# Kernel tuning notes

Hardware: AMD Instinct MI355X
Metric: run time of the kernel (lower is better)

## Reference

```python
import math
import jax
import jax.numpy as jnp
from jax import lax

D_MODEL = 1024
BATCH = 32
SEQ = 256
DEPTH = 2
DEC_BATCH = 2
DEC_SEQ = 1024
PAST_LEN = 512

GRID_W = 64
D_FF = 2816
N_MOD = 9
NORM_EPS = 1e-6
CHUNK = 128
D_SSM = 256
SSM_HEADS = 4
SSM_HEAD_DIM = 64
SSM_STATE = 128
SSM_GROUPS = 2
SSM_CONV = 3
SSM_CONV_CH = D_SSM + 2 * SSM_GROUPS * SSM_STATE
SSM_IN = D_SSM + SSM_CONV_CH + 2 * SSM_HEADS
D_HY = 256
HY_ORDER = 2
HY_CONV = 3
HY_BANDS = 16
HY_EMB = 1 + 2 * HY_BANDS
HY_HIDDEN = 64
HY_FAST_DECAY = 0.3
HY_SLOW_DECAY = 1.5
HY_TARGET = 1e-2
HY_IN = (HY_ORDER + 1) * D_HY
HY_FILT = 2 * HY_ORDER * D_HY
D_RET = 256
RET_HEADS = 4
RET_HEAD_DIM = 64
RET_IN = 4 * D_RET
ATT_HEADS = 4
ATT_KV_HEADS = 2
HEAD_DIM = 64
D_ATT = ATT_HEADS * HEAD_DIM
ATT_IN = D_ATT + 2 * ATT_KV_HEADS * HEAD_DIM
WINDOW = 128
ATT_BLOCK = 128
ROPE_BASE = 10000.0

D_MIX = D_SSM + D_HY + D_RET + D_ATT
D_IN = SSM_IN + HY_IN + RET_IN + ATT_IN


def rmsnorm(x, w):
    xf = x.astype(jnp.float32)
    y = xf * lax.rsqrt(jnp.mean(xf * xf, axis=-1, keepdims=True) + NORM_EPS)
    return y.astype(x.dtype) * w


def modulate(x, shift, scale):
    return x * (1 + scale) + shift


def swiglu(h, w_in, w_out):
    gate, up = jnp.split(h @ w_in, 2, axis=-1)
    return (jax.nn.silu(gate) * up) @ w_out


def centred_conv(x, w, b):
    k, l = w.shape[0], x.shape[1]
    half = k // 2
    xp = jnp.pad(x, ((0, 0), (half, half), (0, 0)))
    out = xp[:, 0:l] * w[0]
    for i in range(1, k):
        out = out + xp[:, i:i + l] * w[i]
    return out + b


def chunked_scan(q, k, v, log_a, s0):
    f32 = jnp.float32
    b, l, h, n = q.shape
    p = v.shape[-1]
    nc = l // CHUNK
    qc = q.astype(f32).reshape(b, nc, CHUNK, h, n)
    kc = k.astype(f32).reshape(b, nc, CHUNK, h, n)
    vc = v.astype(f32).reshape(b, nc, CHUNK, h, p)
    cum = jnp.cumsum(log_a.astype(f32).reshape(b, nc, CHUNK, h), axis=2)
    mask = jnp.tril(jnp.ones((CHUNK, CHUNK), dtype=bool))[None, None, :, :, None]
    seg = cum[:, :, :, None, :] - cum[:, :, None, :, :]
    decay = jnp.exp(jnp.where(mask, seg, -jnp.inf))
    scores = jnp.einsum('bcihn,bcjhn->bcijh', qc, kc) * decay
    y_intra = jnp.einsum('bcijh,bcjhp->bcihp', scores, vc)
    tail = jnp.exp(cum[:, :, -1:, :] - cum)
    inc = jnp.einsum('bcjhn,bcjh,bcjhp->bchnp', kc, tail, vc)
    chunk_decay = jnp.exp(cum[:, :, -1, :])

    def step(s, inp):
        d, dinc = inp
        return d[..., None, None] * s + dinc, s

    s_final, s_prev = lax.scan(step, s0.astype(f32), (jnp.moveaxis(chunk_decay, 1, 0), jnp.moveaxis(inc, 1, 0)))
    s_prev = jnp.moveaxis(s_prev, 0, 1)
    y_inter = jnp.einsum('bcihn,bcih,bchnp->bcihp', qc, jnp.exp(cum), s_prev)
    y = (y_intra + y_inter).reshape(b, l, h, p).astype(v.dtype)
    return y, s_final


def bidir_scan(q, k_f, k_b, v, la_f, la_b, s0):
    y_f, s_f = chunked_scan(q, k_f, v, la_f, s0[:, 0])
    fl = lambda a: jnp.flip(a, axis=1)
    y_b, s_b = chunked_scan(fl(q), fl(k_b), fl(v), fl(la_b), s0[:, 1])
    return y_f + fl(y_b), jnp.stack([s_f, s_b], axis=1)


def ssd_mixer(u, conv_w, conv_b, dt_bias, a_log, d_skip, norm_w, s0):
    b, l, _ = u.shape
    z = u[..., :D_SSM]
    xbc = jax.nn.silu(centred_conv(u[..., D_SSM:D_SSM + SSM_CONV_CH], conv_w, conv_b))
    dt_raw = u[..., D_SSM + SSM_CONV_CH:].reshape(b, l, 2, SSM_HEADS)
    xs = xbc[..., :D_SSM].reshape(b, l, SSM_HEADS, SSM_HEAD_DIM)
    gs = SSM_GROUPS * SSM_STATE
    rep = SSM_HEADS // SSM_GROUPS
    bm = jnp.repeat(xbc[..., D_SSM:D_SSM + gs].reshape(b, l, SSM_GROUPS, SSM_STATE), rep, axis=2)
    cm = jnp.repeat(xbc[..., D_SSM + gs:].reshape(b, l, SSM_GROUPS, SSM_STATE), rep, axis=2)
    dt = jax.nn.softplus(dt_raw.astype(jnp.float32) + dt_bias.astype(jnp.float32))
    log_a = dt * (-jnp.exp(a_log.astype(jnp.float32)))
    k_f = bm * dt[:, :, 0, :, None]
    k_b = bm * dt[:, :, 1, :, None]
    y, s = bidir_scan(cm, k_f, k_b, xs, log_a[:, :, 0], log_a[:, :, 1], s0)
    y = (y + d_skip[:, None] * xs).reshape(b, l, D_SSM)
    return rmsnorm(y * jax.nn.silu(z), norm_w), s


def hyena_filters(l, w1, b1, w2, b2, w3, freq):
    f32 = jnp.float32
    pos = jnp.arange(l, dtype=f32)
    t = pos / (l - 1)
    bands = jnp.linspace(1e-4, HY_BANDS - 1, HY_BANDS, dtype=f32)
    ang = (2.0 * math.pi / l) * pos[:, None] * bands[None, :]
    feats = jnp.concatenate([t[:, None], jnp.cos(ang), -jnp.sin(ang)], axis=-1)
    fr = freq.astype(f32)
    h = jnp.sin(fr * (feats @ w1.astype(f32) + b1.astype(f32)))
    h = jnp.sin(fr * (h @ w2.astype(f32) + b2.astype(f32)))
    h = (h @ w3.astype(f32)).reshape(l, 2, HY_ORDER, D_HY)
    max_decay = math.log(HY_TARGET) / HY_FAST_DECAY
    min_decay = math.log(HY_TARGET) / HY_SLOW_DECAY
    deltas = jnp.abs(jnp.linspace(min_decay, max_decay, D_HY, dtype=f32))
    h = h * jnp.exp(-t[:, None] * deltas[None, :])[:, None, None, :]
    h_fwd, h_bwd = h[:, 0], h[:, 1]
    return jnp.concatenate([h_fwd, jnp.zeros((1, HY_ORDER, D_HY), f32), h_bwd[:0:-1]], axis=0)


def fft_long_conv(z, kern, d_bias):
    l = z.shape[1]
    zf = z.astype(jnp.float32)
    zk = jnp.fft.rfft(zf, n=2 * l, axis=1)
    kk = jnp.fft.rfft(kern, axis=0)
    y = jnp.fft.irfft(zk * kk[None], n=2 * l, axis=1)[:, :l]
    return (y + zf * d_bias.astype(jnp.float32)).astype(z.dtype)


def hyena_mixer(u, conv_w, conv_b, w1, b1, w2, b2, w3, freq, d_bias):
    l = u.shape[1]
    uc = centred_conv(u, conv_w, conv_b)
    v, x1, x2 = jnp.split(uc, 3, axis=-1)
    kern = hyena_filters(l, w1, b1, w2, b2, w3, freq)
    z = x1 * fft_long_conv(v, kern[:, 0], d_bias[0])
    z = x2 * fft_long_conv(z, kern[:, 1], d_bias[1])
    return z


def retention_mixer(u, decay_logit, gn_w, s0):
    b, l, _ = u.shape
    q, k, v, g = jnp.split(u, 4, axis=-1)
    hs = lambda a: a.reshape(b, l, RET_HEADS, RET_HEAD_DIM)
    q, k, v = hs(q), hs(k) * RET_HEAD_DIM ** -0.5, hs(v)
    log_g = jax.nn.log_sigmoid(decay_logit.astype(jnp.float32))
    la_f = jnp.broadcast_to(log_g[0], (b, l, RET_HEADS))
    la_b = jnp.broadcast_to(log_g[1], (b, l, RET_HEADS))
    y, s = bidir_scan(q, k, k, v, la_f, la_b, s0)
    yf = y.astype(jnp.float32)
    mu = jnp.mean(yf, axis=-1, keepdims=True)
    var = jnp.mean(jnp.square(yf - mu), axis=-1, keepdims=True)
    yn = ((yf - mu) * lax.rsqrt(var + NORM_EPS)).reshape(b, l, D_RET).astype(u.dtype) * gn_w
    return yn * jax.nn.silu(g), s


def axial_rope(x):
    l = x.shape[1]
    n_rows = l // GRID_W
    rows = jnp.repeat(jnp.arange(n_rows, dtype=jnp.float32), GRID_W)
    cols = jnp.tile(jnp.arange(GRID_W, dtype=jnp.float32), n_rows)
    nf = HEAD_DIM // 4
    inv = ROPE_BASE ** (-jnp.arange(nf, dtype=jnp.float32) / nf)

    def rot(xh, pos):
        ang = pos[:, None] * inv[None, :]
        c = jnp.cos(ang)[None, :, None, :]
        s = jnp.sin(ang)[None, :, None, :]
        x1 = xh[..., :nf].astype(jnp.float32)
        x2 = xh[..., nf:].astype(jnp.float32)
        return jnp.concatenate([x1 * c - x2 * s, x1 * s + x2 * c], axis=-1)

    half = HEAD_DIM // 2
    return jnp.concatenate([rot(x[..., :half], rows), rot(x[..., half:], cols)], axis=-1).astype(x.dtype)


def context_attention(q, k, v, sink):
    b, l = q.shape[:2]
    g = ATT_HEADS // ATT_KV_HEADS
    nb = l // ATT_BLOCK
    qb = q.reshape(b, nb, ATT_BLOCK, ATT_KV_HEADS, g, HEAD_DIM)
    sink_l = sink.astype(jnp.float32).reshape(ATT_KV_HEADS, g)[None, :, :, None, None]
    scale = HEAD_DIM ** -0.5

    def block(i):
        qi = lax.dynamic_index_in_dim(qb, i, axis=1, keepdims=False)
        s = jnp.einsum('bqkgd,bskd->bkgqs', qi, k).astype(jnp.float32) * scale
        s = jnp.concatenate([jnp.broadcast_to(sink_l, s.shape[:-1] + (1,)), s], axis=-1)
        p = jax.nn.softmax(s, axis=-1)[..., 1:].astype(v.dtype)
        return jnp.einsum('bkgqs,bskd->bqkgd', p, v)

    o = lax.map(block, jnp.arange(nb))
    return jnp.moveaxis(o, 0, 1).reshape(b, l, D_ATT)


def latent_attention(q, k, v, ck, cv, sink):
    b, l = q.shape[:2]
# ... rest of the reference not shown
```

## Files before the change

kernel.hip:

```cpp
#include <hip/hip_runtime.h>
#include <hip/hip_cooperative_groups.h>
#include <cstdio>
#include <cstdint>
namespace cg = cooperative_groups;

#ifndef MK_EN
#define MK_EN 0xFFFF
#endif
#define EN(b) ((MK_EN >> (b)) & 1)
#ifndef MK_KEEP
#define MK_KEEP 0x3F
#endif
#ifndef MK_REP
#define MK_REP 0
#endif
#define REP(b) ((MK_REP >> (b)) & 1)
#ifndef MK_MULTI
#define MK_MULTI 0
#endif

#define GAS __attribute__((address_space(1)))
#define LAS __attribute__((address_space(3)))
typedef unsigned short bf16;
typedef float f32x4 __attribute__((ext_vector_type(4)));
// ... 212 lines not shown
constexpr int U_Z = 0, U_XBC = 256, U_DT = 1024, U_HY = 1032, U_RET = 1800, U_ATT = 2824;
constexpr float EPS = 1e-6f;
constexpr int NPHASE = 25;

constexpr size_t MiB = 1u << 20;
constexpr size_t WS_CTL = 0, CTL_ZERO_BYTES = 65536;
constexpr int CW_BAR = 4096;
constexpr size_t WS_MOD = 1 * MiB;
constexpr size_t WS_HK = 2 * MiB, HK_LAYER = 6 * MiB, HK1024_OFF = 1310720;
constexpr size_t WS_W = 14 * MiB, W_LAYER = 42 * MiB;
constexpr size_t W_IN0 = 0, W_IN1 = 11 * MiB, W_OUT0 = 22 * MiB, W_OUT1 = 22 * MiB + 5767168, W_MI = 33 * MiB, W_MO = 40 * MiB;
constexpr size_t WS_H = 98 * MiB;
constexpr size_t WS_YMIX = 118 * MiB;
constexpr size_t WS_UA = 138 * MiB;
constexpr size_t WS_XBC = 208 * MiB;
constexpr size_t WS_QK = 238 * MiB;
constexpr size_t WS_YS = 253 * MiB;
constexpr size_t WS_YR = 273 * MiB;
constexpr size_t WS_Z1 = 293 * MiB;
constexpr size_t WS_APC = 303 * MiB;
constexpr size_t WS_APL = 320 * MiB;
constexpr size_t WS_END = 335 * MiB;
constexpr size_t APC_ML = (size_t)8192 * 4 * 2 * 64 * 4, APL_ML = (size_t)2048 * 4 * 7 * 64 * 4;

constexpr size_t O_Y = 0, O_CK = 10485760, O_CV = 12582912, O_SSD = 14680064, O_RET = 18874368;

constexpr int LDS_BYTES = 147456;

struct Args { const float* in[35]; float* out; unsigned char* ws; int ph_lo, ph_hi; };
typedef const __attribute__((address_space(4))) unsigned char* kargp_t;
// ... 168 lines not shown
        for (int h = 0; h < 6; ++h) {
            const float x = bf2f(ur[U_ATT + h * 64 + lane]);
            const float ss = wave_sum(x * x);
            float y = x * rsqrtf(ss * (1.0f / 64.0f) + EPS) * (h < 4 ? qwl : kwl);
            if (h >= 4 && sq < 32) AOUT()[O_CK + ((((size_t)sq * 2 + li) * 256 + pos) * 2 + (h - 4)) * 64 + lane] = y;
            if (sq >= 32) { const float yp = __shfl_xor(y, 16); y = (ri < 16) ? y * cs - yp * sn : yp * sn + y * cs; }
            QK[(size_t)tok * 384 + h * 64 + lane] = y;
        }
        if (sq < 32) {
#pragma unroll
            for (int kv = 0; kv < 2; ++kv) AOUT()[O_CV + ((((size_t)sq * 2 + li) * 256 + pos) * 2 + kv) * 64 + lane] = bf2f(ur[U_ATT + 384 + kv * 64 + lane]);
        }
    }
}

typedef short sbf16x8 __attribute__((ext_vector_type(8)));
typedef float sf32x16 __attribute__((ext_vector_type(16)));
#define SC_MFMA(a, b, c) __builtin_amdgcn_mfma_f32_32x32x16_bf16((a), (b), (c), 0, 0, 0)
template <int N, bool SSD>
__device__ __forceinline__ void cscan_item(int li, int sq, int h, unsigned char* lds, int tid, int lane, int wave) {
    constexpr int RS = N + 8, TS = 72;
    constexpr int O_CQ = 0, O_BK = O_CQ + 64 * RS * 2, O_BKT = O_BK + 64 * RS * 2, O_VT = O_BKT + N * TS * 2, O_VWT = O_VT + 64 * TS * 2, O_ST = O_VWT + 64 * TS * 2,
                  O_YX = O_ST + 64 * RS * 2, O_SC = O_YX + 16384;
    static_assert(O_SC + 4096 <= 131072, "chunk scan LDS");
    constexpr int GR = 2 * (N / 8) + 8, R = (64 * GR) / NTHR;
    static_assert((64 * GR) % NTHR == 0, "chunk loader");
    int L, base; seq_info(sq, L, base);
    const int nch = L >> 6, g = h >> 1;
    const bf16* src = SSD ? (const bf16*)(AWS() + WS_XBC) : (const bf16*)(AWS() + WS_UA);
    const int sstr = SSD ? 768 : DINP;
    const int qoff = SSD ? 512 + g * 128 : U_RET + h * 64, koff = SSD ? 256 + g * 128 : U_RET + 256 + h * 64, voff = SSD ? h * 64 : U_RET + 512 + h * 64;
    float* Yout = (float*)(AWS() + (SSD ? WS_YS : WS_YR));
    float* sc = (float*)(lds + O_SC);
    const int r = lane & 31, hh = lane >> 5;
    float dtb_f = 0.f, dtb_b = 0.f, an_f = 0.f, an_b = 0.f;
    if (SSD) { dtb_f = INP(17)[(li * 2 + 0) * 4 + h]; dtb_b = INP(17)[(li * 2 + 1) * 4 + h]; an_f = -__expf(INP(18)[(li * 2 + 0) * 4 + h]); an_b = -__expf(INP(18)[(li * 2 + 1) * 4 + h]); }
    else { const float d0 = INP(30)[(li * 2 + 0) * 4 + h], d1 = INP(30)[(li * 2 + 1) * 4 + h];
        an_f = -log1pf(__expf(-d0)); an_b = -log1pf(__expf(-d1)); }
    const bool has_state = SSD || wave < 4;
    const int nt = SSD ? (wave & 3) : (wave & 1), pt_s = SSD ? (wave >> 2) : ((wave >> 1) & 1);
    const int it = wave & 1, pt = (wave >> 1) & 1, kh = wave >> 2;
    uint4 pre[R]; float p_raw_f = 0.f, p_raw_b = 0.f;

    for (int pass = 0; pass < 2; ++pass) {
        sf32x16 accS;
        if (has_state) {
            if (sq < 32) {
#pragma unroll
                for (int i = 0; i < 16; ++i) accS[i] = 0.f;
            } else {
                const float* s0 = INP(SSD ? 4 : 5) + ((((size_t)(sq - 32) * 2 + li) * 2 + pass) * 4 + h) * (size_t)(N * 64);
#pragma unroll
                for (int i = 0; i < 16; ++i) accS[i] = s0[(32 * nt + (i & 3) + 8 * (i >> 2) + 4 * hh) * 64 + 32 * pt_s + r];
            }
        }
        auto issue = [&](int c) {
#pragma unroll
            for (int q = 0; q < R; ++q) { const int gi0 = tid + NTHR * q, j = gi0 & 63, gi = gi0 >> 6; const size_t tok = (size_t)base + c * 64 + j;
                const int col = gi < N / 8 ? qoff + 8 * gi : (gi < N / 4 ? koff + 8 * (gi - N / 8) : voff + 8 * (gi - N / 4));
                pre[q] = *(const uint4*)(src + tok * sstr + col); }
            if (SSD && tid < 64) { const bf16* up = (const bf16*)(AWS() + WS_UA) + ((size_t)base + c * 64 + tid) * DINP + U_DT + h; p_raw_f = bf2f(up[0]); p_raw_b = bf2f(up[4]); }
        };
        issue(pass ? nch - 1 : 0);
        for (int cc = 0; cc < nch; ++cc) {
            const int c = pass ? nch - 1 - cc : cc;
            __syncthreads();
            if (wave == 0) {
                float dtf, dtbk, laf, lab;
                if (SSD) { const float xf = p_raw_f + dtb_f, xb = p_raw_b + dtb_b; dtf = xf > 20.f ? xf : log1pf(__expf(xf)); dtbk = xb > 20.f ? xb : log1pf(__expf(xb)); laf = dtf * an_f; lab = dtbk * an_b; }
                else { dtf = 0.125f; dtbk = 0.125f; laf = an_f; lab = an_b; }
                float cf = laf, rc = lab;
#pragma unroll
                for (int o = 1; o < 64; o <<= 1) { const float t1 = __shfl_up(cf, o), t2 = __shfl_down(rc, o); if (lane >= o) cf += t1; if (lane + o < 64) rc += t2; }
                const float cfl = __shfl(cf, 63), rc0 = __shfl(rc, 0);
                sc[lane] = cf; sc[64 + lane] = rc; sc[128 + lane] = dtf; sc[192 + lane] = dtbk;
                sc[256 + lane] = dtf * __expf(cfl - cf); sc[320 + lane] = dtbk * __expf(rc0 - rc);
                sc[384 + lane] = __expf(cf); sc[448 + lane] = __expf(rc);
                if (lane == 0) { sc[512] = __expf(cfl); sc[513] = __expf(rc0); }
            }
            __syncthreads();
            {
                const float* wsc = sc + (pass ? 320 : 256);
#pragma unroll
                for (int q = 0; q < R; ++q) { const int gi0 = tid + NTHR * q, j = gi0 & 63, gi = gi0 >> 6; const uint4 v = pre[q];
                    if (gi < N / 8) { *(uint4*)(lds + O_CQ + (j * RS + 8 * gi) * 2) = v; }
                    else if (gi < N / 4) { const int n0 = 8 * (gi - N / 8);
                        if (pass == 0) *(uint4*)(lds + O_BK + (j * RS + n0) * 2) = v;
                        bf16* bt = (bf16*)(lds + O_BKT) + n0 * TS + j; const unsigned w[4] = {v.x, v.y, v.z, v.w};
#pragma unroll
                        for (int e = 0; e < 4; ++e) { bt[(2 * e) * TS] = (bf16)(w[e] & 0xffffu); bt[(2 * e + 1) * TS] = (bf16)(w[e] >> 16); } }
                    else { const int p0 = 8 * (gi - N / 4); const float wj = wsc[j];
                        bf16* vt = (bf16*)(lds + O_VT) + p0 * TS + j; bf16* vw = (bf16*)(lds + O_VWT) + p0 * TS + j; const unsigned w[4] = {v.x, v.y, v.z, v.w};
#pragma unroll
                        for (int e = 0; e < 4; ++e) { const bf16 lo = (bf16)(w[e] & 0xffffu), hi = (bf16)(w[e] >> 16);
                            if (pass == 0) { vt[(2 * e) * TS] = lo; vt[(2 * e + 1) * TS] = hi; }
                            vw[(2 * e) * TS] = (bf16)f2bf(bf2f(lo) * wj); vw[(2 * e + 1) * TS] = (bf16)f2bf(bf2f(hi) * wj); } }
                }
                if (has_state) { bf16* st = (bf16*)(lds + O_ST) + (32 * pt_s + r) * RS + 32 * nt + 4 * hh;
#pragma unroll
                    for (int gq = 0; gq < 4; ++gq) { u32x2 o; o.x = pk2(accS[4 * gq], accS[4 * gq + 1]); o.y = pk2(accS[4 * gq + 2], accS[4 * gq + 3]); *(u32x2*)(st + 8 * gq) = o; } }
            }
            if (cc + 1 < nch) issue(pass ? c - 1 : c + 1);
            __syncthreads();
            sf32x16 accY, accQ;
#pragma unroll
            for (int i = 0; i < 16; ++i) { accY[i] = 0.f; accQ[i] = 0.f; }
            if (pass == 0) {
                sf32x16 gt;
#pragma unroll
                for (int i = 0; i < 16; ++i) gt[i] = 0.f;
                const unsigned char* ap = lds + O_BK + ((32 * kh + r) * RS + 8 * hh) * 2; const unsigned char* bp = lds + O_CQ + ((32 * it + r) * RS + 8 * hh) * 2;
#pragma unroll
                for (int s2 = 0; s2 < N / 16; ++s2) gt = SC_MFMA(*(const sbf16x8*)(ap + 32 * s2), *(const sbf16x8*)(bp + 32 * s2), gt);
                const float cfi = sc[32 * it + r], rci = sc[64 + 32 * it + r];
                float m[16];
#pragma unroll
                for (int e = 0; e < 16; ++e) { const int jl = (e & 3) + 8 * (e >> 2) + 4 * hh, j = 32 * kh + jl;
                    float f = 0.f;
                    if (kh < it || (kh == it && jl <= r)) f = sc[128 + j] * __expf(cfi - sc[j]);
                    if (kh > it || (kh == it && jl >= r)) f += sc[192 + j] * __expf(rci - sc[64 + j]);
                    m[e] = gt[e] * f; }
                const unsigned char* vp = lds + O_VT + ((32 * pt + r) * TS + 32 * kh + 4 * hh) * 2;
#pragma unroll
                for (int s2 = 0; s2 < 2; ++s2) {
                    u32x4 av; av.x = pk2(m[8 * s2 + 0], m[8 * s2 + 1]); av.y = pk2(m[8 * s2 + 2], m[8 * s2 + 3]); av.z = pk2(m[8 * s2 + 4], m[8 * s2 + 5]); av.w = pk2(m[8 * s2 + 6], m[8 * s2 + 7]);
                    const u32x2 b0 = *(const u32x2*)(vp + (16 * s2) * 2), b1 = *(const u32x2*)(vp + (16 * s2 + 8) * 2);
                    u32x4 bv; bv.x = b0.x; bv.y = b0.y; bv.z = b1.x; bv.w = b1.y;
                    accY = SC_MFMA(__builtin_bit_cast(sbf16x8, av), __builtin_bit_cast(sbf16x8, bv), accY);
                }
            }
            {
                const unsigned char* ap = lds + O_CQ + ((32 * it + r) * RS + (N / 2) * kh + 8 * hh) * 2; const unsigned char* bp = lds + O_ST + ((32 * pt + r) * RS + (N / 2) * kh + 8 * hh) * 2;
#pragma unroll
                for (int s2 = 0; s2 < N / 32; ++s2) accQ = SC_MFMA(*(const sbf16x8*)(ap + 32 * s2), *(const sbf16x8*)(bp + 32 * s2), accQ);
            }
            {
                const float* esc = sc + (pass ? 448 : 384) + 32 * it + 4 * hh;
#pragma unroll
                for (int e = 0; e < 16; ++e) accY[e] += esc[(e & 3) + 8 * (e >> 2)] * accQ[e];
            }
            float* yx = (float*)(lds + O_YX) + (it + 2 * pt) * 1024;
            if (kh == 1) {
#pragma unroll
                for (int e = 0; e < 16; ++e) yx[e * 64 + lane] = accY[e];
            }
            if (has_state) {
                const float dA = sc[512 + pass];
#pragma unroll
                for (int i = 0; i < 16; ++i) accS[i] *= dA;
                const unsigned char* ap = lds + O_BKT + ((32 * nt + r) * TS + 8 * hh) * 2; const unsigned char* bp = lds + O_VWT + ((32 * pt_s + r) * TS + 8 * hh) * 2;
#pragma unroll
                for (int s2 = 0; s2 < 4; ++s2) accS = SC_MFMA(*(const sbf16x8*)(ap + 32 * s2), *(const sbf16x8*)(bp + 32 * s2), accS);
            }
            __syncthreads();
            if (kh == 0) {
                float* yo = Yout + (size_t)pass * TT * 256 + ((size_t)base + c * 64 + 32 * it + 4 * hh) * 256 + h * 64 + 32 * pt + r;
#pragma unroll
                for (int e = 0; e < 16; ++e) yo[(size_t)((e & 3) + 8 * (e >> 2)) * 256] = accY[e] + yx[e * 64 + lane];
            }
        }
        if (has_state && sq < 32) {
            float* so = AOUT() + (SSD ? O_SSD : O_RET) + ((((size_t)sq * 2 + li) * 2 + pass) * 4 + h) * (size_t)(N * 64);
#pragma unroll
            for (int i = 0; i < 16; ++i) so[(32 * nt + (i & 3) + 8 * (i >> 2) + 4 * hh) * 64 + 32 * pt_s + r] = accS[i];
        }
    }
}

__device__ __forceinline__ void attn_item(int li, int sq, int kvh, int qb, int kt, unsigned char* lds, int tid, int lane, int wave) {
    int L, base; seq_info(sq, L, base);
    const bool lat = sq >= 32;
    const float* QK = (const float*)(AWS() + WS_QK); const bf16* U = (const bf16*)(AWS() + WS_UA);
    float* Ks = (float*)lds; float* Vs = Ks + 128 * 64;
    const int kb = qb + kt - 5;
    __syncthreads();
#pragma unroll
    for (int r = 0; r < 4; ++r) { const int e = tid + NTHR * r, j = e >> 4, c4 = (e & 15) * 4;
        f32x4 kq, vq;
        if (lat && kt < 4) { const size_t ci = ((((size_t)(sq - 32) * 2 + li) * 512 + kt * 128 + j) * 2 + kvh) * 64 + c4; kq = *(const f32x4*)(INP(2) + ci); vq = *(const f32x4*)(INP(3) + ci); }
        else { const size_t tok = (size_t)base + (lat ? kb : kt) * 128 + j; kq = *(const f32x4*)(QK + tok * 384 + 256 + kvh * 64 + c4);
// ... 31 lines not shown
    if (khalf == 1) { mg[0] = m; mg[1] = l;
#pragma unroll
        for (int i = 0; i < 16; ++i) *(f32x4*)(mg + 4 + 4 * i) = o[i]; }
    __syncthreads();
    if (khalf == 0) { const float m1 = mg[0], l1 = mg[1]; const float M = fmaxf(m, m1), c0 = __expf(m - M), c1 = __expf(m1 - M);
        mg[0] = M; mg[1] = l * c0 + l1 * c1;
#pragma unroll
        for (int i = 0; i < 16; ++i) { const f32x4 o1 = *(const f32x4*)(mg + 4 + 4 * i); *(f32x4*)(mg + 4 + 4 * i) = o[i] * c0 + o1 * c1; } }
    __syncthreads();
    float* OP = (float*)(AWS() + (lat ? WS_APL : WS_APC)); float* MLp = (float*)(AWS() + (lat ? WS_APL + APL_ML : WS_APC + APC_ML));
    const int NS = lat ? 7 : 2; const size_t tb = lat ? (size_t)(base - TCTX) : (size_t)base;
    for (int pr = wave * 32; pr < wave * 32 + 32; ++pr) { const int qq = pr & 127, hd = kvh * 2 + (pr >> 7);
        const size_t idx = ((tb + qb * 128 + qq) * 4 + hd) * NS + kt; const float* src = (const float*)lds + pr * 68;
        OP[idx * 64 + lane] = src[4 + lane];
        if (lane < 2) MLp[idx * 2 + lane] = src[lane]; }
}

typedef short hbf16x8 __attribute__((ext_vector_type(8)));
typedef float f32x16 __attribute__((ext_vector_type(16)));
constexpr int HY_FIL = 0, HY_Z = 32768, HY_XG = 49152, HY_ZERO = 65536;
template <int ORDER>
__device__ __forceinline__ void hyena_mfma_item(int li, int lat, int cq, int sgp, unsigned char* lds, int tid, int lane, int wave) {
    const int L = lat ? 1024 : 256, T = L >> 5, c0 = cq * 4;
    const float* Hk = (const float*)(AWS() + WS_HK + (size_t)li * HK_LAYER + (lat ? HK1024_OFF : 0)) + (size_t)ORDER * (2 * L - 1) * 256 + c0;
    const bf16* U = (const bf16*)(AWS() + WS_UA); bf16* Z1T = (bf16*)(AWS() + WS_Z1);
    const float* cw = INP(21) + li * 3 * 768; const float* cb = INP(22) + li * 768;
    bf16* FIL = (bf16*)(lds + HY_FIL); bf16* Zs = (bf16*)(lds + HY_Z); bf16* XG = (bf16*)(lds + HY_XG);
    __syncthreads();
    for (int lam = tid; lam < 2 * L - 1; lam += NTHR) {
        const f32x4 f = *(const f32x4*)(Hk + (size_t)lam * 256); const int x = 2 * L - 2 - lam;
// ... 226 lines not shown
                pg8::EpiSwiglu E{(bf16*)(AWS() + WS_UA), DFF};
                if (EN(2)) pg8::gemm_phase<pg8::EpiSwiglu, pg8::StaticOrder, true, true>((LAS unsigned char*)lds, g, S, E, tid);
            } else if (k == 2 || k == 8 || k == 11) {
                const bool mix = (k == 8);
                pg8::Gemm g{(const bf16*)(AWS() + (mix ? WS_YMIX : WS_UA)), (const bf16*)(wl + (mix ? W_MO : (k == 2 ? W_OUT0 : W_OUT1))), TT, D, mix ? D : DFF};
                pg8::StaticOrder S; S.init(TT, D, G, bid);
                const int gi = k == 2 ? 2 : (k == 8 ? 5 : 8);
                pg8::EpiResid E{xc, xl, (rep + 1 < nrep) ? (float*)(AWS() + WS_XBC) : xbuf, modl + gi * 1024, mix ? 1.0f : 0.5f};
                if (EN(3)) pg8::gemm_phase<pg8::EpiResid, pg8::StaticOrder, true, true>((LAS unsigned char*)lds, g, S, E, tid);
            } else if (k == 4) {
                pg8::Gemm g{(const bf16*)(AWS() + WS_H), (const bf16*)(wl + W_MI), TT, DINP, D};
                pg8::StaticOrder S; S.init(TT, DINP, G, bid);
                pg8::EpiBf16 E{(bf16*)(AWS() + WS_UA), DINP};
                if (EN(4)) pg8::gemm_phase<pg8::EpiBf16, pg8::StaticOrder, true, true>((LAS unsigned char*)lds, g, S, E, tid);
            } else if (k == 5) {
                if (EN(5)) m1_phase(li, gw, NGW, lane);
            } else if (k == 6) {
                for (;;) {
                    int it = dq_next(ctl + ph + 32 * rep, qslot, threadIdx.x);
                    if (it >= 1072) break;
                    int tid = threadIdx.x, li = (ph - 1) / 12; asm volatile("" : "+v"(tid)); asm volatile("" : "+s"(li));
                    const int lane = tid & 63, wave = __builtin_amdgcn_readfirstlane(tid >> 6);
                    if (it < 8) { for (int rr = 0; rr <= REP(8); ++rr) cscan_item<128, true>(li, 32 + (it >> 2), it & 3, lds, tid, lane, wave); continue; } it -= 8;
                    if (it < 8) { for (int rr = 0; rr <= REP(9); ++rr) cscan_item<64, false>(li, 32 + (it >> 2), it & 3, lds, tid, lane, wave); continue; } it -= 8;
                    if (it < 64) { if (EN(9)) hyena_mfma_item<0>(li, 1, it, 0, lds, tid, lane, wave); continue; } it -= 64;
                    if (it < 224) { const int kt = it % 7, r = it / 7, qb = r & 7, kvh = (r >> 3) & 1, b = r >> 4;
                        if ((kt == 4 && qb == 0) || (kt == 6 && qb == 7)) continue;
                        for (int rr = 0; rr <= REP(10); ++rr) attn_item(li, 32 + b, kvh, qb, kt, lds, tid, lane, wave); continue; } it -= 224;
                    if (it < 128) { for (int rr = 0; rr <= REP(8); ++rr) cscan_item<128, true>(li, it >> 2, it & 3, lds, tid, lane, wave); continue; } it -= 128;
                    if (it < 128) { for (int rr = 0; rr <= REP(9); ++rr) cscan_item<64, false>(li, it >> 2, it & 3, lds, tid, lane, wave); continue; } it -= 128;
                    if (it < 256) { for (int rr = 0; rr <= REP(10); ++rr) attn_item(li, it >> 3, (it >> 2) & 1, (it >> 1) & 1, it & 1, lds, tid, lane, wave); continue; } it -= 256;
                    if (EN(9)) hyena_mfma_item<0>(li, 0, it >> 2, it & 3, lds, tid, lane, wave);
                }
            } else if (k == 7) {
                for (;;) {
                    int it = dq_next(ctl + ph + 32 * rep, qslot, threadIdx.x);
                    if (it >= 1600) break;
                    int tid = threadIdx.x, li = (ph - 1) / 12; asm volatile("" : "+v"(tid)); asm volatile("" : "+s"(li));
                    const int lane = tid & 63, wave = __builtin_amdgcn_readfirstlane(tid >> 6);
                    if (it < 64) { if (EN(10)) hyena_mfma_item<1>(li, 1, it, 0, lds, tid, lane, wave); continue; } it -= 64;
                    if (it < 256) { if (EN(10)) hyena_mfma_item<1>(li, 0, it >> 2, it & 3, lds, tid, lane, wave); continue; } it -= 256;
                    for (int rr = 0; rr <= REP(12); ++rr) finalize_token(li, it * 8 + wave, lane);
                }
            }
        }
        }
// ... 36 lines not shown
```

Before: 2.075 ms.

## Split chunk scans per direction, precompute SSD scalars, and use MFMA attention items

The chunk scan's forward and backward passes become separate work items, which doubles the SSD and retention item count in the dynamic queue. Outputs are written to per-pass buffers so the two directions no longer serialize inside one block. The per-chunk dt/softplus/cumsum scalars are now computed once in an earlier phase into a new workspace region instead of by wave 0 behind an extra barrier in every chunk. Attention items switch to a new MFMA-based bf16 kernel. The trade-offs are extra global traffic for the scalars and per-pass outputs, bf16 precision in attention, and a dependency on finalize code summing the two pass buffers.

```diff
diff --git a/kernel.hip b/kernel.hip
--- a/kernel.hip
+++ b/kernel.hip
@@ -250,6 +250,7 @@
 constexpr size_t WS_YMIX = 118 * MiB;
 constexpr size_t WS_UA = 138 * MiB;
 constexpr size_t WS_XBC = 208 * MiB;
+constexpr size_t WS_SCAL = 223 * MiB;
 constexpr size_t WS_QK = 238 * MiB;
 constexpr size_t WS_YS = 253 * MiB;
 constexpr size_t WS_YR = 273 * MiB;
@@ -448,11 +449,31 @@
     }
 }
 
+__device__ __forceinline__ void ssd_scalars(int li, int gw, int NGW, int lane) {
+    const bf16* U = (const bf16*)(AWS() + WS_UA); float* SCG = (float*)(AWS() + WS_SCAL);
+    for (int job = gw; job < 640; job += NGW) {
+        const int cg = job >> 2, h = job & 3;
+        const float dtb_f = INP(17)[(li * 2 + 0) * 4 + h], dtb_b = INP(17)[(li * 2 + 1) * 4 + h], an_f = -__expf(INP(18)[(li * 2 + 0) * 4 + h]), an_b = -__expf(INP(18)[(li * 2 + 1) * 4 + h]);
+        const bf16* up = U + ((size_t)cg * 64 + lane) * DINP + U_DT + h;
+        const float xf = bf2f(up[0]) + dtb_f, xb = bf2f(up[4]) + dtb_b;
+        const float dtf = xf > 20.f ? xf : log1pf(__expf(xf)), dtbk = xb > 20.f ? xb : log1pf(__expf(xb));
+        float cf = dtf * an_f, rc = dtbk * an_b;
+#pragma unroll
+        for (int o = 1; o < 64; o <<= 1) { const float t1 = __shfl_up(cf, o), t2 = __shfl_down(rc, o); if (lane >= o) cf += t1; if (lane + o < 64) rc += t2; }
+        const float cfl = __shfl(cf, 63), rc0 = __shfl(rc, 0);
+        float* o = SCG + (size_t)job * 576;
+        o[lane] = cf; o[64 + lane] = rc; o[128 + lane] = dtf; o[192 + lane] = dtbk;
+        o[256 + lane] = dtf * __expf(cfl - cf); o[320 + lane] = dtbk * __expf(rc0 - rc);
+        o[384 + lane] = __expf(cf); o[448 + lane] = __expf(rc);
+        if (lane == 0) { o[512] = __expf(cfl); o[513] = __expf(rc0); o[514] = 0.f; o[515] = 0.f; }
+    }
+}
+
 typedef short sbf16x8 __attribute__((ext_vector_type(8)));
 typedef float sf32x16 __attribute__((ext_vector_type(16)));
 #define SC_MFMA(a, b, c) __builtin_amdgcn_mfma_f32_32x32x16_bf16((a), (b), (c), 0, 0, 0)
 template <int N, bool SSD>
-__device__ __forceinline__ void cscan_item(int li, int sq, int h, unsigned char* lds, int tid, int lane, int wave) {
+__device__ __forceinline__ void cscan_item(int li, int sq, int h, int pass, unsigned char* lds, int tid, int lane, int wave) {
     constexpr int RS = N + 8, TS = 72;
     constexpr int O_CQ = 0, O_BK = O_CQ + 64 * RS * 2, O_BKT = O_BK + 64 * RS * 2, O_VT = O_BKT + N * TS * 2, O_VWT = O_VT + 64 * TS * 2, O_ST = O_VWT + 64 * TS * 2,
                   O_YX = O_ST + 64 * RS * 2, O_SC = O_YX + 16384;
@@ -464,140 +485,130 @@
     const bf16* src = SSD ? (const bf16*)(AWS() + WS_XBC) : (const bf16*)(AWS() + WS_UA);
     const int sstr = SSD ? 768 : DINP;
     const int qoff = SSD ? 512 + g * 128 : U_RET + h * 64, koff = SSD ? 256 + g * 128 : U_RET + 256 + h * 64, voff = SSD ? h * 64 : U_RET + 512 + h * 64;
-    float* Yout = (float*)(AWS() + (SSD ? WS_YS : WS_YR));
+    float* Yout = (float*)(AWS() + (SSD ? WS_YS : WS_YR)) + (size_t)pass * TT * 256;
+    const float* SCG = (const float*)(AWS() + WS_SCAL) + ((size_t)(base >> 6) * 4 + h) * 576;
     float* sc = (float*)(lds + O_SC);
     const int r = lane & 31, hh = lane >> 5;
-    float dtb_f = 0.f, dtb_b = 0.f, an_f = 0.f, an_b = 0.f;
-    if (SSD) { dtb_f = INP(17)[(li * 2 + 0) * 4 + h]; dtb_b = INP(17)[(li * 2 + 1) * 4 + h]; an_f = -__expf(INP(18)[(li * 2 + 0) * 4 + h]); an_b = -__expf(INP(18)[(li * 2 + 1) * 4 + h]); }
-    else { const float d0 = INP(30)[(li * 2 + 0) * 4 + h], d1 = INP(30)[(li * 2 + 1) * 4 + h];
-        an_f = -log1pf(__expf(-d0)); an_b = -log1pf(__expf(-d1)); }
     const bool has_state = SSD || wave < 4;
     const int nt = SSD ? (wave & 3) : (wave & 1), pt_s = SSD ? (wave >> 2) : ((wave >> 1) & 1);
     const int it = wave & 1, pt = (wave >> 1) & 1, kh = wave >> 2;
-    uint4 pre[R]; float p_raw_f = 0.f, p_raw_b = 0.f;
-
-    for (int pass = 0; pass < 2; ++pass) {
-        sf32x16 accS;
+    uint4 pre[R]; f32x4 scv = (f32x4){0.f, 0.f, 0.f, 0.f}; float wj = 0.f;
+    __syncthreads();
+    if (!SSD) {
+        const float d0 = INP(30)[(li * 2 + 0) * 4 + h], d1 = INP(30)[(li * 2 + 1) * 4 + h];
+        const float lgf = -log1pf(__expf(-d0)), lgb = -log1pf(__expf(-d1));
+        if (tid < 64) { const float cf = (float)(tid + 1) * lgf, rc = (float)(64 - tid) * lgb;
+            sc[tid] = cf; sc[64 + tid] = rc; sc[128 + tid] = 0.125f; sc[192 + tid] = 0.125f;
+            sc[256 + tid] = 0.125f * __expf((float)(63 - tid) * lgf); sc[320 + tid] = 0.125f * __expf((float)tid * lgb);
+            sc[384 + tid] = __expf(cf); sc[448 + tid] = __expf(rc);
+            if (tid == 0) { sc[512] = __expf(64.f * lgf); sc[513] = __expf(64.f * lgb); } }
+        wj = 0.125f * (pass ? __expf((float)(tid & 63) * lgb) : __expf((float)(63 - (tid & 63)) * lgf));
+    }
+    sf32x16 accS;
+    if (has_state) {
+        if (sq < 32) {
+#pragma unroll
+            for (int i = 0; i < 16; ++i) accS[i] = 0.f;
+        } else {
+            const float* s0 = INP(SSD ? 4 : 5) + ((((size_t)(sq - 32) * 2 + li) * 2 + pass) * 4 + h) * (size_t)(N * 64);
+#pragma unroll
+            for (int i = 0; i < 16; ++i) accS[i] = s0[(32 * nt + (i & 3) + 8 * (i >> 2) + 4 * hh) * 64 + 32 * pt_s + r];
+        }
+    }
+    auto issue = [&](int c) {
+#pragma unroll
+        for (int q = 0; q < R; ++q) { const int gi0 = tid + NTHR * q, j = gi0 & 63, gi = gi0 >> 6; const size_t tok = (size_t)base + c * 64 + j;
+            const int col = gi < N / 8 ? qoff + 8 * gi : (gi < N / 4 ? koff + 8 * (gi - N / 8) : voff + 8 * (gi - N / 4));
+            pre[q] = *(const uint4*)(src + tok * sstr + col); }
+        if (SSD) { const float* scc = SCG + (size_t)c * (4 * 576); wj = scc[(pass ? 320 : 256) + (tid & 63)]; if (tid < 129) scv = *(const f32x4*)(scc + 4 * tid); }
+    };
+    issue(pass ? nch - 1 : 0);
+    for (int cc = 0; cc < nch; ++cc) {
+        const int c = pass ? nch - 1 - cc : cc;
+        {
+#pragma unroll
+            for (int q = 0; q < R; ++q) { const int gi0 = tid + NTHR * q, j = gi0 & 63, gi = gi0 >> 6; const uint4 v = pre[q];
+                if (gi < N / 8) { *(uint4*)(lds + O_CQ + (j * RS + 8 * gi) * 2) = v; }
+                else if (gi < N / 4) { const int n0 = 8 * (gi - N / 8);
+                    if (pass == 0) *(uint4*)(lds + O_BK + (j * RS + n0) * 2) = v;
+                    bf16* bt = (bf16*)(lds + O_BKT) + n0 * TS + j; const unsigned w[4] = {v.x, v.y, v.z, v.w};
+#pragma unroll
+                    for (int e = 0; e < 4; ++e) { bt[(2 * e) * TS] = (bf16)(w[e] & 0xffffu); bt[(2 * e + 1) * TS] = (bf16)(w[e] >> 16); } }
+                else { const int p0 = 8 * (gi - N / 4);
+                    bf16* vt = (bf16*)(lds + O_VT) + p0 * TS + j; bf16* vw = (bf16*)(lds + O_VWT) + p0 * TS + j; const unsigned w[4] = {v.x, v.y, v.z, v.w};
+#pragma unroll
+                    for (int e = 0; e < 4; ++e) { const bf16 lo = (bf16)(w[e] & 0xffffu), hi = (bf16)(w[e] >> 16);
+                        if (pass == 0) { vt[(2 * e) * TS] = lo; vt[(2 * e + 1) * TS] = hi; }
+                        vw[(2 * e) * TS] = (bf16)f2bf(bf2f(lo) * wj); vw[(2 * e + 1) * TS] = (bf16)f2bf(bf2f(hi) * wj); } }
+            }
+            if (SSD && tid < 129) *(f32x4*)(sc + 4 * tid) = scv;
+            if (has_state) { bf16* st = (bf16*)(lds + O_ST) + (32 * pt_s + r) * RS + 32 * nt + 4 * hh;
+#pragma unroll
+                for (int gq = 0; gq < 4; ++gq) { u32x2 o; o.x = pk2(accS[4 * gq], accS[4 * gq + 1]); o.y = pk2(accS[4 * gq + 2], accS[4 * gq + 3]); *(u32x2*)(st + 8 * gq) = o; } }
+        }
+        if (cc + 1 < nch) issue(pass ? c - 1 : c + 1);
+        __syncthreads();
+        sf32x16 accY, accQ;
+#pragma unroll
+        for (int i = 0; i < 16; ++i) { accY[i] = 0.f; accQ[i] = 0.f; }
+        if (pass == 0) {
+            sf32x16 gt;
+#pragma unroll
+            for (int i = 0; i < 16; ++i) gt[i] = 0.f;
+            const unsigned char* ap = lds + O_BK + ((32 * kh + r) * RS + 8 * hh) * 2; const unsigned char* bp = lds + O_CQ + ((32 * it + r) * RS + 8 * hh) * 2;
+#pragma unroll
+            for (int s2 = 0; s2 < N / 16; ++s2) gt = SC_MFMA(*(const sbf16x8*)(ap + 32 * s2), *(const sbf16x8*)(bp + 32 * s2), gt);
+            const float cfi = sc[32 * it + r], rci = sc[64 + 32 * it + r];
+            float m[16];
+#pragma unroll
+            for (int e = 0; e < 16; ++e) { const int jl = (e & 3) + 8 * (e >> 2) + 4 * hh, j = 32 * kh + jl;
+                float f = 0.f;
+                if (kh < it || (kh == it && jl <= r)) f = sc[128 + j] * __expf(cfi - sc[j]);
+                if (kh > it || (kh == it && jl >= r)) f += sc[192 + j] * __expf(rci - sc[64 + j]);
+                m[e] = gt[e] * f; }
+            const unsigned char* vp = lds + O_VT + ((32 * pt + r) * TS + 32 * kh + 4 * hh) * 2;
+#pragma unroll
+            for (int s2 = 0; s2 < 2; ++s2) {
+                u32x4 av; av.x = pk2(m[8 * s2 + 0], m[8 * s2 + 1]); av.y = pk2(m[8 * s2 + 2], m[8 * s2 + 3]); av.z = pk2(m[8 * s2 + 4], m[8 * s2 + 5]); av.w = pk2(m[8 * s2 + 6], m[8 * s2 + 7]);
+                const u32x2 b0 = *(const u32x2*)(vp + (16 * s2) * 2), b1 = *(const u32x2*)(vp + (16 * s2 + 8) * 2);
+                u32x4 bv; bv.x = b0.x; bv.y = b0.y; bv.z = b1.x; bv.w = b1.y;
+                accY = SC_MFMA(__builtin_bit_cast(sbf16x8, av), __builtin_bit_cast(sbf16x8, bv), accY);
+            }
+        }
+        {
+            const unsigned char* ap = lds + O_CQ + ((32 * it + r) * RS + (N / 2) * kh + 8 * hh) * 2; const unsigned char* bp = lds + O_ST + ((32 * pt + r) * RS + (N / 2) * kh + 8 * hh) * 2;
+#pragma unroll
+            for (int s2 = 0; s2 < N / 32; ++s2) accQ = SC_MFMA(*(const sbf16x8*)(ap + 32 * s2), *(const sbf16x8*)(bp + 32 * s2), accQ);
+        }
+        {
+            const float* esc = sc + (pass ? 448 : 384) + 32 * it + 4 * hh;
+#pragma unroll
+            for (int e = 0; e < 16; ++e) accY[e] += esc[(e & 3) + 8 * (e >> 2)] * accQ[e];
+        }
+        float* yx = (float*)(lds + O_YX) + (it + 2 * pt) * 1024;
+        if (kh == 1) {
+#pragma unroll
+            for (int e = 0; e < 16; ++e) yx[e * 64 + lane] = accY[e];
+        }
         if (has_state) {
-            if (sq < 32) {
-#pragma unroll
-                for (int i = 0; i < 16; ++i) accS[i] = 0.f;
-            } else {
-                const float* s0 = INP(SSD ? 4 : 5) + ((((size_t)(sq - 32) * 2 + li) * 2 + pass) * 4 + h) * (size_t)(N * 64);
-#pragma unroll
-                for (int i = 0; i < 16; ++i) accS[i] = s0[(32 * nt + (i & 3) + 8 * (i >> 2) + 4 * hh) * 64 + 32 * pt_s + r];
-            }
-        }
-        auto issue = [&](int c) {
-#pragma unroll
-            for (int q = 0; q < R; ++q) { const int gi0 = tid + NTHR * q, j = gi0 & 63, gi = gi0 >> 6; const size_t tok = (size_t)base + c * 64 + j;
-                const int col = gi < N / 8 ? qoff + 8 * gi : (gi < N / 4 ? koff + 8 * (gi - N / 8) : voff + 8 * (gi - N / 4));
-                pre[q] = *(const uint4*)(src + tok * sstr + col); }
-            if (SSD && tid < 64) { const bf16* up = (const bf16*)(AWS() + WS_UA) + ((size_t)base + c * 64 + tid) * DINP + U_DT + h; p_raw_f = bf2f(up[0]); p_raw_b = bf2f(up[4]); }
-        };
-        issue(pass ? nch - 1 : 0);
-        for (int cc = 0; cc < nch; ++cc) {
-            const int c = pass ? nch - 1 - cc : cc;
-            __syncthreads();
-            if (wave == 0) {
-                float dtf, dtbk, laf, lab;
-                if (SSD) { const float xf = p_raw_f + dtb_f, xb = p_raw_b + dtb_b; dtf = xf > 20.f ? xf : log1pf(__expf(xf)); dtbk = xb > 20.f ? xb : log1pf(__expf(xb)); laf = dtf * an_f; lab = dtbk * an_b; }
-                else { dtf = 0.125f; dtbk = 0.125f; laf = an_f; lab = an_b; }
-                float cf = laf, rc = lab;
-#pragma unroll
-                for (int o = 1; o < 64; o <<= 1) { const float t1 = __shfl_up(cf, o), t2 = __shfl_down(rc, o); if (lane >= o) cf += t1; if (lane + o < 64) rc += t2; }
-                const float cfl = __shfl(cf, 63), rc0 = __shfl(rc, 0);
-                sc[lane] = cf; sc[64 + lane] = rc; sc[128 + lane] = dtf; sc[192 + lane] = dtbk;
-                sc[256 + lane] = dtf * __expf(cfl - cf); sc[320 + lane] = dtbk * __expf(rc0 - rc);
-                sc[384 + lane] = __expf(cf); sc[448 + lane] = __expf(rc);
-                if (lane == 0) { sc[512] = __expf(cfl); sc[513] = __expf(rc0); }
-            }
-            __syncthreads();
-            {
-                const float* wsc = sc + (pass ? 320 : 256);
-#pragma unroll
-                for (int q = 0; q < R; ++q) { const int gi0 = tid + NTHR * q, j = gi0 & 63, gi = gi0 >> 6; const uint4 v = pre[q];
-                    if (gi < N / 8) { *(uint4*)(lds + O_CQ + (j * RS + 8 * gi) * 2) = v; }
-                    else if (gi < N / 4) { const int n0 = 8 * (gi - N / 8);
-                        if (pass == 0) *(uint4*)(lds + O_BK + (j * RS + n0) * 2) = v;
-                        bf16* bt = (bf16*)(lds + O_BKT) + n0 * TS + j; const unsigned w[4] = {v.x, v.y, v.z, v.w};
-#pragma unroll
-                        for (int e = 0; e < 4; ++e) { bt[(2 * e) * TS] = (bf16)(w[e] & 0xffffu); bt[(2 * e + 1) * TS] = (bf16)(w[e] >> 16); } }
-                    else { const int p0 = 8 * (gi - N / 4); const float wj = wsc[j];
-                        bf16* vt = (bf16*)(lds + O_VT) + p0 * TS + j; bf16* vw = (bf16*)(lds + O_VWT) + p0 * TS + j; const unsigned w[4] = {v.x, v.y, v.z, v.w};
-#pragma unroll
-                        for (int e = 0; e < 4; ++e) { const bf16 lo = (bf16)(w[e] & 0xffffu), hi = (bf16)(w[e] >> 16);
-                            if (pass == 0) { vt[(2 * e) * TS] = lo; vt[(2 * e + 1) * TS] = hi; }
-                            vw[(2 * e) * TS] = (bf16)f2bf(bf2f(lo) * wj); vw[(2 * e + 1) * TS] = (bf16)f2bf(bf2f(hi) * wj); } }
-                }
-                if (has_state) { bf16* st = (bf16*)(lds + O_ST) + (32 * pt_s + r) * RS + 32 * nt + 4 * hh;
-#pragma unroll
-                    for (int gq = 0; gq < 4; ++gq) { u32x2 o; o.x = pk2(accS[4 * gq], accS[4 * gq + 1]); o.y = pk2(accS[4 * gq + 2], accS[4 * gq + 3]); *(u32x2*)(st + 8 * gq) = o; } }
-            }
-            if (cc + 1 < nch) issue(pass ? c - 1 : c + 1);
-            __syncthreads();
-            sf32x16 accY, accQ;
-#pragma unroll
-            for (int i = 0; i < 16; ++i) { accY[i] = 0.f; accQ[i] = 0.f; }
-            if (pass == 0) {
-                sf32x16 gt;
-#pragma unroll
-                for (int i = 0; i < 16; ++i) gt[i] = 0.f;
-                const unsigned char* ap = lds + O_BK + ((32 * kh + r) * RS + 8 * hh) * 2; const unsigned char* bp = lds + O_CQ + ((32 * it + r) * RS + 8 * hh) * 2;
-#pragma unroll
-                for (int s2 = 0; s2 < N / 16; ++s2) gt = SC_MFMA(*(const sbf16x8*)(ap + 32 * s2), *(const sbf16x8*)(bp + 32 * s2), gt);
-                const float cfi = sc[32 * it + r], rci = sc[64 + 32 * it + r];
-                float m[16];
-#pragma unroll
-                for (int e = 0; e < 16; ++e) { const int jl = (e & 3) + 8 * (e >> 2) + 4 * hh, j = 32 * kh + jl;
-                    float f = 0.f;
-                    if (kh < it || (kh == it && jl <= r)) f = sc[128 + j] * __expf(cfi - sc[j]);
-                    if (kh > it || (kh == it && jl >= r)) f += sc[192 + j] * __expf(rci - sc[64 + j]);
-                    m[e] = gt[e] * f; }
-                const unsigned char* vp = lds + O_VT + ((32 * pt + r) * TS + 32 * kh + 4 * hh) * 2;
-#pragma unroll
-                for (int s2 = 0; s2 < 2; ++s2) {
-                    u32x4 av; av.x = pk2(m[8 * s2 + 0], m[8 * s2 + 1]); av.y = pk2(m[8 * s2 + 2], m[8 * s2 + 3]); av.z = pk2(m[8 * s2 + 4], m[8 * s2 + 5]); av.w = pk2(m[8 * s2 + 6], m[8 * s2 + 7]);
-                    const u32x2 b0 = *(const u32x2*)(vp + (16 * s2) * 2), b1 = *(const u32x2*)(vp + (16 * s2 + 8) * 2);
-                    u32x4 bv; bv.x = b0.x; bv.y = b0.y; bv.z = b1.x; bv.w = b1.y;
-                    accY = SC_MFMA(__builtin_bit_cast(sbf16x8, av), __builtin_bit_cast(sbf16x8, bv), accY);
-                }
-            }
-            {
-                const unsigned char* ap = lds + O_CQ + ((32 * it + r) * RS + (N / 2) * kh + 8 * hh) * 2; const unsigned char* bp = lds + O_ST + ((32 * pt + r) * RS + (N / 2) * kh + 8 * hh) * 2;
-#pragma unroll
-                for (int s2 = 0; s2 < N / 32; ++s2) accQ = SC_MFMA(*(const sbf16x8*)(ap + 32 * s2), *(const sbf16x8*)(bp + 32 * s2), accQ);
-            }
-            {
-                const float* esc = sc + (pass ? 448 : 384) + 32 * it + 4 * hh;
-#pragma unroll
-                for (int e = 0; e < 16; ++e) accY[e] += esc[(e & 3) + 8 * (e >> 2)] * accQ[e];
-            }
-            float* yx = (float*)(lds + O_YX) + (it + 2 * pt) * 1024;
-            if (kh == 1) {
-#pragma unroll
-                for (int e = 0; e < 16; ++e) yx[e * 64 + lane] = accY[e];
-            }
-            if (has_state) {
-                const float dA = sc[512 + pass];
-#pragma unroll
-                for (int i = 0; i < 16; ++i) accS[i] *= dA;
-                const unsigned char* ap = lds + O_BKT + ((32 * nt + r) * TS + 8 * hh) * 2; const unsigned char* bp = lds + O_VWT + ((32 * pt_s + r) * TS + 8 * hh) * 2;
-#pragma unroll
-                for (int s2 = 0; s2 < 4; ++s2) accS = SC_MFMA(*(const sbf16x8*)(ap + 32 * s2), *(const sbf16x8*)(bp + 32 * s2), accS);
-            }
-            __syncthreads();
-            if (kh == 0) {
-                float* yo = Yout + (size_t)pass * TT * 256 + ((size_t)base + c * 64 + 32 * it + 4 * hh) * 256 + h * 64 + 32 * pt + r;
-#pragma unroll
-                for (int e = 0; e < 16; ++e) yo[(size_t)((e & 3) + 8 * (e >> 2)) * 256] = accY[e] + yx[e * 64 + lane];
-            }
-        }
-        if (has_state && sq < 32) {
-            float* so = AOUT() + (SSD ? O_SSD : O_RET) + ((((size_t)sq * 2 + li) * 2 + pass) * 4 + h) * (size_t)(N * 64);
-#pragma unroll
-            for (int i = 0; i < 16; ++i) so[(32 * nt + (i & 3) + 8 * (i >> 2) + 4 * hh) * 64 + 32 * pt_s + r] = accS[i];
-        }
+            const float dA = sc[512 + pass];
+#pragma unroll
+            for (int i = 0; i < 16; ++i) accS[i] *= dA;
+            const unsigned char* ap = lds + O_BKT + ((32 * nt + r) * TS + 8 * hh) * 2; const unsigned char* bp = lds + O_VWT + ((32 * pt_s + r) * TS + 8 * hh) * 2;
+#pragma unroll
+            for (int s2 = 0; s2 < 4; ++s2) accS = SC_MFMA(*(const sbf16x8*)(ap + 32 * s2), *(const sbf16x8*)(bp + 32 * s2), accS);
+        }
+        __syncthreads();
+        if (kh == 0) {
+            float* yo = Yout + ((size_t)base + c * 64 + 32 * it + 4 * hh) * 256 + h * 64 + 32 * pt + r;
+#pragma unroll
+            for (int e = 0; e < 16; ++e) yo[(size_t)((e & 3) + 8 * (e >> 2)) * 256] = accY[e] + yx[e * 64 + lane];
+        }
+    }
+    if (has_state && sq < 32) {
+        float* so = AOUT() + (SSD ? O_SSD : O_RET) + ((((size_t)sq * 2 + li) * 2 + pass) * 4 + h) * (size_t)(N * 64);
+#pragma unroll
+        for (int i = 0; i < 16; ++i) so[(32 * nt + (i & 3) + 8 * (i >> 2) + 4 * hh) * 64 + 32 * pt_s + r] = accS[i];
     }
 }
 
@@ -659,6 +670,76 @@
         const size_t idx = ((tb + qb * 128 + qq) * 4 + hd) * NS + kt; const float* src = (const float*)lds + pr * 68;
         OP[idx * 64 + lane] = src[4 + lane];
         if (lane < 2) MLp[idx * 2 + lane] = src[lane]; }
+}
+
+
+__device__ __forceinline__ void attn_mfma_item(int li, int sq, int kvh, int qb, int kt, unsigned char* lds, int tid, int lane, int wave) {
+    constexpr int KSTR = 72, VSTR = 136, O_KS = 0, O_VTS = 128 * KSTR * 2;
+    int L, base; seq_info(sq, L, base);
+    const bool lat = sq >= 32;
+    const float* QK = (const float*)(AWS() + WS_QK); const bf16* U = (const bf16*)(AWS() + WS_UA);
+    const int kb = qb + kt - 5;
+    __syncthreads();
+#pragma unroll
+    for (int q = 0; q < 4; ++q) { const int gI = tid + NTHR * q, key = gI & 127, d4 = (gI >> 7) * 4;
+        f32x4 kq, vq;
+        if (lat && kt < 4) { const size_t ci = ((((size_t)(sq - 32) * 2 + li) * 512 + kt * 128 + key) * 2 + kvh) * 64 + d4; kq = *(const f32x4*)(INP(2) + ci); vq = *(const f32x4*)(INP(3) + ci); }
+        else { const size_t tok = (size_t)base + (lat ? kb : kt) * 128 + key; kq = *(const f32x4*)(QK + tok * 384 + 256 + kvh * 64 + d4);
+            const u16x4 w = *(const u16x4*)(U + tok * DINP + U_ATT + 384 + kvh * 64 + d4); vq = (f32x4){bf2f(w.x), bf2f(w.y), bf2f(w.z), bf2f(w.w)}; }
+        u32x2 kw; kw.x = pk2(kq.x, kq.y); kw.y = pk2(kq.z, kq.w);
+        *(u32x2*)(lds + O_KS + (key * KSTR + d4) * 2) = kw;
+        bf16* vt = (bf16*)(lds + O_VTS) + d4 * VSTR + key;
+        vt[0] = (bf16)f2bf(vq.x); vt[VSTR] = (bf16)f2bf(vq.y); vt[2 * VSTR] = (bf16)f2bf(vq.z); vt[3 * VSTR] = (bf16)f2bf(vq.w); }
+    const int r = lane & 31, hh = lane >> 5, head = kvh * 2 + (wave >> 2), q0 = 32 * (wave & 3);
+    const size_t qtok = (size_t)base + qb * 128 + q0 + r;
+    sbf16x8 qf[4];
+#pragma unroll
+    for (int s2 = 0; s2 < 4; ++s2) { const float* qp = QK + qtok * 384 + head * 64 + 16 * s2 + 8 * hh; const f32x4 a0 = *(const f32x4*)qp * 0.125f, a1 = *(const f32x4*)(qp + 4) * 0.125f;
+        u32x4 w; w.x = pk2(a0.x, a0.y); w.y = pk2(a0.z, a0.w); w.z = pk2(a1.x, a1.y); w.w = pk2(a1.z, a1.w); qf[s2] = __builtin_bit_cast(sbf16x8, w); }
+    __syncthreads();
+    sf32x16 st[4];
+#pragma unroll
+    for (int t4 = 0; t4 < 4; ++t4) {
+#pragma unroll
+        for (int i = 0; i < 16; ++i) st[t4][i] = 0.f;
+        const unsigned char* ap = lds + O_KS + ((32 * t4 + r) * KSTR + 8 * hh) * 2;
+#pragma unroll
+        for (int s2 = 0; s2 < 4; ++s2) st[t4] = SC_MFMA(*(const sbf16x8*)(ap + 32 * s2), qf[s2], st[t4]);
+    }
+    const bool masked = lat && kt >= 4;
+    const int qpos = qb * 128 + q0 + r;
+    float m = -1e30f;
+#pragma unroll
+    for (int t4 = 0; t4 < 4; ++t4)
+#pragma unroll
+        for (int e = 0; e < 16; ++e) { if (masked) { const int d = qpos - (kb * 128 + 32 * t4 + (e & 3) + 8 * (e >> 2) + 4 * hh); if (d > 128 || d < -128) st[t4][e] = -1e30f; }
+            m = fmaxf(m, st[t4][e]); }
+    m = fmaxf(m, __shfl_xor(m, 32));
+    float l = 0.f;
+#pragma unroll
+    for (int t4 = 0; t4 < 4; ++t4)
+#pragma unroll
+        for (int e = 0; e < 16; ++e) { const float p = __expf(st[t4][e] - m); st[t4][e] = p; l += p; }
+    l += __shfl_xor(l, 32);
+    sf32x16 o0, o1;
+#pragma unroll
+    for (int i = 0; i < 16; ++i) { o0[i] = 0.f; o1[i] = 0.f; }
+#pragma unroll
+    for (int t4 = 0; t4 < 4; ++t4)
+#pragma unroll
+        for (int s2 = 0; s2 < 2; ++s2) {
+            u32x4 av; av.x = pk2(st[t4][8 * s2 + 0], st[t4][8 * s2 + 1]); av.y = pk2(st[t4][8 * s2 + 2], st[t4][8 * s2 + 3]); av.z = pk2(st[t4][8 * s2 + 4], st[t4][8 * s2 + 5]); av.w = pk2(st[t4][8 * s2 + 6], st[t4][8 * s2 + 7]);
+            const sbf16x8 a8 = __builtin_bit_cast(sbf16x8, av);
+            const unsigned char* vp = lds + O_VTS + (r * VSTR + 32 * t4 + 16 * s2 + 4 * hh) * 2;
+            { const u32x2 b0 = *(const u32x2*)vp, b1 = *(const u32x2*)(vp + 16); u32x4 bv; bv.x = b0.x; bv.y = b0.y; bv.z = b1.x; bv.w = b1.y; o0 = SC_MFMA(a8, __builtin_bit_cast(sbf16x8, bv), o0); }
+            { const u32x2 b0 = *(const u32x2*)(vp + 32 * VSTR * 2), b1 = *(const u32x2*)(vp + 32 * VSTR * 2 + 16); u32x4 bv; bv.x = b0.x; bv.y = b0.y; bv.z = b1.x; bv.w = b1.y; o1 = SC_MFMA(a8, __builtin_bit_cast(sbf16x8, bv), o1); }
+        }
+    float* OP = (float*)(AWS() + (lat ? WS_APL : WS_APC)); float* MLp = (float*)(AWS() + (lat ? WS_APL + APL_ML : WS_APC + APC_ML));
+    const int NS = lat ? 7 : 2; const size_t tb = lat ? (size_t)(base - TCTX) : (size_t)base;
+#pragma unroll
+    for (int e = 0; e < 16; ++e) { const int qr = (e & 3) + 8 * (e >> 2) + 4 * hh; const size_t idx = ((tb + qb * 128 + q0 + qr) * 4 + head) * NS + kt;
+        OP[idx * 64 + r] = o0[e]; OP[idx * 64 + 32 + r] = o1[e]; }
+    if (hh == 0) { const size_t idx = ((tb + qb * 128 + q0 + r) * 4 + head) * NS + kt; *(f32x2*)(MLp + idx * 2) = (f32x2){m, l}; }
 }
 
 typedef short hbf16x8 __attribute__((ext_vector_type(8)));
@@ -915,22 +996,22 @@
                 pg8::EpiBf16 E{(bf16*)(AWS() + WS_UA), DINP};
                 if (EN(4)) pg8::gemm_phase<pg8::EpiBf16, pg8::StaticOrder, true, true>((LAS unsigned char*)lds, g, S, E, tid);
             } else if (k == 5) {
-                if (EN(5)) m1_phase(li, gw, NGW, lane);
+                if (EN(5)) { m1_phase(li, gw, NGW, lane); ssd_scalars(li, gw, NGW, lane); }
             } else if (k == 6) {
                 for (;;) {
                     int it = dq_next(ctl + ph + 32 * rep, qslot, threadIdx.x);
-                    if (it >= 1072) break;
+                    if (it >= 1344) break;
                     int tid = threadIdx.x, li = (ph - 1) / 12; asm volatile("" : "+v"(tid)); asm volatile("" : "+s"(li));
                     const int lane = tid & 63, wave = __builtin_amdgcn_readfirstlane(tid >> 6);
-                    if (it < 8) { for (int rr = 0; rr <= REP(8); ++rr) cscan_item<128, true>(li, 32 + (it >> 2), it & 3, lds, tid, lane, wave); continue; } it -= 8;
-                    if (it < 8) { for (int rr = 0; rr <= REP(9); ++rr) cscan_item<64, false>(li, 32 + (it >> 2), it & 3, lds, tid, lane, wave); continue; } it -= 8;
+                    if (it < 16) { for (int rr = 0; rr <= REP(8); ++rr) cscan_item<128, true>(li, 32 + ((it >> 2) & 1), it & 3, it >> 3, lds, tid, lane, wave); continue; } it -= 16;
+                    if (it < 16) { for (int rr = 0; rr <= REP(9); ++rr) cscan_item<64, false>(li, 32 + ((it >> 2) & 1), it & 3, it >> 3, lds, tid, lane, wave); continue; } it -= 16;
                     if (it < 64) { if (EN(9)) hyena_mfma_item<0>(li, 1, it, 0, lds, tid, lane, wave); continue; } it -= 64;
                     if (it < 224) { const int kt = it % 7, r = it / 7, qb = r & 7, kvh = (r >> 3) & 1, b = r >> 4;
                         if ((kt == 4 && qb == 0) || (kt == 6 && qb == 7)) continue;
-                        for (int rr = 0; rr <= REP(10); ++rr) attn_item(li, 32 + b, kvh, qb, kt, lds, tid, lane, wave); continue; } it -= 224;
-                    if (it < 128) { for (int rr = 0; rr <= REP(8); ++rr) cscan_item<128, true>(li, it >> 2, it & 3, lds, tid, lane, wave); continue; } it -= 128;
-                    if (it < 128) { for (int rr = 0; rr <= REP(9); ++rr) cscan_item<64, false>(li, it >> 2, it & 3, lds, tid, lane, wave); continue; } it -= 128;
-                    if (it < 256) { for (int rr = 0; rr <= REP(10); ++rr) attn_item(li, it >> 3, (it >> 2) & 1, (it >> 1) & 1, it & 1, lds, tid, lane, wave); continue; } it -= 256;
+                        for (int rr = 0; rr <= REP(10); ++rr) attn_mfma_item(li, 32 + b, kvh, qb, kt, lds, tid, lane, wave); continue; } it -= 224;
+                    if (it < 256) { for (int rr = 0; rr <= REP(8); ++rr) cscan_item<128, true>(li, it >> 3, (it >> 1) & 3, it & 1, lds, tid, lane, wave); continue; } it -= 256;
+                    if (it < 256) { for (int rr = 0; rr <= REP(9); ++rr) cscan_item<64, false>(li, it >> 3, (it >> 1) & 3, it & 1, lds, tid, lane, wave); continue; } it -= 256;
+                    if (it < 256) { for (int rr = 0; rr <= REP(10); ++rr) attn_mfma_item(li, it >> 3, (it >> 2) & 1, (it >> 1) & 1, it & 1, lds, tid, lane, wave); continue; } it -= 256;
                     if (EN(9)) hyena_mfma_item<0>(li, 0, it >> 2, it & 3, lds, tid, lane, wave);
                 }
             } else if (k == 7) {
```

Result: faster. 1.850 ms (-10.9%).
